# Kernel optimization log

Measured on AMD Instinct MI355X. Metric: run time of the kernel, lower is better.

The kernel has to match this reference:

```python
"""One inference step of a 2-layer hybrid streaming encoder trunk (Hymba-style parallel head groups).

Each layer: x += W_out[ retention_group(n) || shortconv_group(n) ] with n = RMSNorm(x), where both
head groups read slices of ONE combined input projection of n; then x += SqReLU-MLP(RMSNorm(x)).
A final RMSNorm is applied. Retention is multi-scale per-head exponential decay (RetNet), computed in
its chunkwise-recurrent form (chunks of CHUNK frames, scan over chunks) with rotary q/k and a
per-head group norm + swish output gate. The short-conv group computes B * conv3(C * h) with a causal
depthwise width-3 convolution.

Inputs:
  x_prompt   (BATCH, SEQ, D_MODEL)            first SEQ frames of BATCH new streams, positions 0..SEQ-1
  x_sample   (DEC_BATCH, DEC_SEQ, D_MODEL)     next frames of running streams, positions PAST_LEN..PAST_LEN+DEC_SEQ-1
  state_ret  (DEPTH, DEC_BATCH, N_RET_HEADS, RET_HEAD_DIM, RET_HEAD_DIM)  retention state after PAST_LEN frames
  state_conv (DEPTH, DEC_BATCH, CONV_K-1, CONV_WIDTH)   last 2 conv-input rows (C*h) of the past
  weights (stacked over DEPTH where per-layer).
Returns tuple:
  (y_prompt         (BATCH, SEQ, D_MODEL),
   y_sample         (DEC_BATCH, DEC_SEQ, D_MODEL),
   new_ret_prompt   (DEPTH, BATCH, N_RET_HEADS, RET_HEAD_DIM, RET_HEAD_DIM),
   new_conv_prompt  (DEPTH, BATCH, CONV_K-1, CONV_WIDTH),
   new_ret_sample   (DEPTH, DEC_BATCH, N_RET_HEADS, RET_HEAD_DIM, RET_HEAD_DIM),
   new_conv_sample  (DEPTH, DEC_BATCH, CONV_K-1, CONV_WIDTH))
"""
import jax, jax.numpy as jnp
from jax import lax

D_MODEL = 1024
BATCH = 8
SEQ = 4096
DEPTH = 2
DEC_BATCH = 16
DEC_SEQ = 16
PAST_LEN = 2048

CHUNK = 64
MIX_WIDTH = D_MODEL
RET_WIDTH = MIX_WIDTH // 2
CONV_WIDTH = MIX_WIDTH - RET_WIDTH
N_RET_HEADS = 4
RET_HEAD_DIM = RET_WIDTH // N_RET_HEADS
CONV_K = 3
D_FF = 4 * D_MODEL
ROPE_BASE = 10000.0
RMS_EPS = 1e-6
GN_EPS = 1e-5
IN_COLS = 4 * RET_WIDTH + 3 * CONV_WIDTH
SPLITS = [RET_WIDTH, 2 * RET_WIDTH, 3 * RET_WIDTH, 4 * RET_WIDTH,
          4 * RET_WIDTH + CONV_WIDTH, 4 * RET_WIDTH + 2 * CONV_WIDTH]


def rms_norm(x, w):
    xf = x.astype(jnp.float32)
    y = xf * lax.rsqrt(jnp.mean(xf * xf, axis=-1, keepdims=True) + RMS_EPS)
    return (y * w.astype(jnp.float32)).astype(x.dtype)


def retention_log_decay():
    return jnp.log(1.0 - jnp.exp2(-5.0 - jnp.arange(N_RET_HEADS, dtype=jnp.float32)))


def rope(x, pos):
    half = RET_HEAD_DIM // 2
    inv = ROPE_BASE ** (-jnp.arange(half, dtype=jnp.float32) / half)
    ang = pos.astype(jnp.float32)[:, None] * inv[None, :]
    cos = jnp.cos(ang)[None, :, None, :]
    sin = jnp.sin(ang)[None, :, None, :]
    x1, x2 = x[..., :half], x[..., half:]
    return jnp.concatenate([x1 * cos - x2 * sin, x1 * sin + x2 * cos], axis=-1)


def retention_chunkwise(q, k, v, r0, chunk):
    """o_n = sum_{m<=n} gamma^(n-m) (q_n . k_m) v_m, via chunkwise recurrence.
    q, k, v (B, L, H, d) float32; r0 (B, H, d, d). Returns o (B, L, H, d), final state."""
    b, l, h, d = q.shape
    nc = l // chunk

    def to_chunks(t):
        return t.reshape(b, nc, chunk, h, d).transpose(1, 0, 3, 2, 4)

    lg = retention_log_decay()
    idx = jnp.arange(chunk, dtype=jnp.float32)
    diff = idx[:, None] - idx[None, :]
    causal = diff >= 0
    dmat = jnp.where(causal[None], jnp.exp(jnp.where(causal, diff, 0.0)[None] * lg[:, None, None]), 0.0)
    q_dec = jnp.exp((idx[None, :] + 1.0) * lg[:, None])
    k_dec = jnp.exp((chunk - 1.0 - idx[None, :]) * lg[:, None])
    chunk_dec = jnp.exp(chunk * lg)

    def step(r, qkv):
        qc, kc, vc = qkv
        s = jnp.einsum('bhnd,bhmd->bhnm', qc, kc) * dmat[None]
        o = (jnp.einsum('bhnm,bhmv->bhnv', s, vc)
             + jnp.einsum('bhnd,bhdv->bhnv', qc * q_dec[None, :, :, None], r))
        r = (r * chunk_dec[None, :, None, None]
             + jnp.einsum('bhmd,bhmv->bhdv', kc * k_dec[None, :, :, None], vc))
        return r, o

    r_final, o = lax.scan(step, r0, (to_chunks(q), to_chunks(k), to_chunks(v)))
    o = o.transpose(1, 0, 3, 2, 4).reshape(b, l, h, d)
    return o, r_final


def hybrid_layer(x, pos, r0, conv_buf, chunk, ln1_w, w_in, conv_w, ret_norm_w, w_out,
                 ln2_w, w_up, w_down):
    b, l, _ = x.shape
    n = rms_norm(x, ln1_w)
    proj = n @ w_in
    q, k, v, g, gate_b, gate_c, hc = jnp.split(proj, SPLITS, axis=-1)

    shp = (b, l, N_RET_HEADS, RET_HEAD_DIM)
    qf = rope(q.reshape(shp).astype(jnp.float32), pos)
    kf = rope(k.reshape(shp).astype(jnp.float32), pos) * (RET_HEAD_DIM ** -0.5)
    vf = v.reshape(shp).astype(jnp.float32)
    o, r_new = retention_chunkwise(qf, kf, vf, r0.astype(jnp.float32), chunk)
    mu = jnp.mean(o, axis=-1, keepdims=True)
    oc = o - mu
    o = oc * lax.rsqrt(jnp.mean(oc * oc, axis=-1, keepdims=True) + GN_EPS)
    o = o.reshape(b, l, RET_WIDTH) * ret_norm_w.astype(jnp.float32)
    ret_out = (jax.nn.silu(g.astype(jnp.float32)) * o).astype(x.dtype)

    u = gate_c * hc
    padded = jnp.concatenate([conv_buf.astype(u.dtype), u], axis=1)
    z = padded[:, 0:l] * conv_w[:, 0]
    for j in range(1, CONV_K):
        z = z + padded[:, j:j + l] * conv_w[:, j]
    conv_out = gate_b * z
    new_buf = padded[:, l:]

    x = x + jnp.concatenate([ret_out, conv_out], axis=-1) @ w_out

    h2 = rms_norm(x, ln2_w)
    x = x + jnp.square(jax.nn.relu(h2 @ w_up)) @ w_down
    return x, r_new, new_buf


def setup_inputs(seed: int = 0) -> dict:
    key = jax.random.key(seed)
    ks = jax.random.split(key, 13)
    f32 = jnp.float32
    nrm = jax.random.normal
    return {
        "x_prompt": nrm(ks[0], (BATCH, SEQ, D_MODEL), f32),
        "x_sample": nrm(ks[1], (DEC_BATCH, DEC_SEQ, D_MODEL), f32),
        "state_ret": 0.1 * nrm(ks[2], (DEPTH, DEC_BATCH, N_RET_HEADS, RET_HEAD_DIM, RET_HEAD_DIM), f32),
        "state_conv": nrm(ks[3], (DEPTH, DEC_BATCH, CONV_K - 1, CONV_WIDTH), f32),
        "ln1_w": 1.0 + 0.02 * nrm(ks[4], (DEPTH, D_MODEL), f32),
        "w_in": nrm(ks[5], (DEPTH, D_MODEL, IN_COLS), f32) * D_MODEL ** -0.5,
        "conv_w": nrm(ks[6], (DEPTH, CONV_WIDTH, CONV_K), f32) * CONV_K ** -0.5,
        "ret_norm_w": 1.0 + 0.02 * nrm(ks[7], (DEPTH, RET_WIDTH), f32),
        "w_out": nrm(ks[8], (DEPTH, MIX_WIDTH, D_MODEL), f32) * MIX_WIDTH ** -0.5,
        "ln2_w": 1.0 + 0.02 * nrm(ks[9], (DEPTH, D_MODEL), f32),
        "w_mlp_up": nrm(ks[10], (DEPTH, D_MODEL, D_FF), f32) * D_MODEL ** -0.5,
        "w_mlp_down": nrm(ks[11], (DEPTH, D_FF, D_MODEL), f32) * D_FF ** -0.5,
        "ln_f_w": 1.0 + 0.02 * nrm(ks[12], (D_MODEL,), f32),
    }


def reference(x_prompt, x_sample, state_ret, state_conv, ln1_w, w_in, conv_w, ret_norm_w,
              w_out, ln2_w, w_mlp_up, w_mlp_down, ln_f_w):
    b_p, l_p, _ = x_prompt.shape
    b_s, l_s, _ = x_sample.shape
    pos_p = jnp.arange(l_p)
    pos_s = PAST_LEN + jnp.arange(l_s)
    chunk_p = min(CHUNK, l_p)
    chunk_s = l_s

    xp, xs = x_prompt, x_sample
    ret_p, conv_p, ret_s, conv_s = [], [], [], []
    for i in range(DEPTH):
        r0_p = jnp.zeros((b_p, N_RET_HEADS, RET_HEAD_DIM, RET_HEAD_DIM), jnp.float32)
        buf0_p = jnp.zeros((b_p, CONV_K - 1, CONV_WIDTH), x_prompt.dtype)
        xp, rp, bp = hybrid_layer(xp, pos_p, r0_p, buf0_p, chunk_p, ln1_w[i], w_in[i], conv_w[i],
                                  ret_norm_w[i], w_out[i], ln2_w[i], w_mlp_up[i], w_mlp_down[i])
        xs, rs, bs = hybrid_layer(xs, pos_s, state_ret[i], state_conv[i], chunk_s, ln1_w[i], w_in[i],
                                  conv_w[i], ret_norm_w[i], w_out[i], ln2_w[i], w_mlp_up[i],
                                  w_mlp_down[i])
        ret_p.append(rp)
        conv_p.append(bp)
        ret_s.append(rs)
        conv_s.append(bs)

    y_prompt = rms_norm(xp, ln_f_w)
    y_sample = rms_norm(xs, ln_f_w)
    new_ret_prompt = jnp.stack(ret_p).astype(state_ret.dtype)
    new_conv_prompt = jnp.stack(conv_p).astype(state_conv.dtype)
    new_ret_sample = jnp.stack(ret_s).astype(state_ret.dtype)
    new_conv_sample = jnp.stack(conv_s).astype(state_conv.dtype)
    return (y_prompt, y_sample, new_ret_prompt, new_conv_prompt, new_ret_sample, new_conv_sample)
```

## Files before the change

kernel.hip:

```cpp
#include <hip/hip_runtime.h>
#include <hip/hip_cooperative_groups.h>
#include <cstdio>
#include <cstdint>
namespace cg = cooperative_groups;
namespace pg8 {
#define PG8_LAS __attribute__((address_space(3)))
typedef unsigned short bf16_t;
typedef short bf16x8 __attribute__((ext_vector_type(8)));
typedef float f32x4 __attribute__((ext_vector_type(4)));
typedef unsigned u32x4 __attribute__((ext_vector_type(4)));
constexpr int BM = 256, BK = 64, HALF = 128, HTB = HALF * BK * 2  , STAGE_BYTES = 8 * HTB, NXCD = 8, WGM = 8;

__host__ __device__ __forceinline__ int lds_byte(int r, int c) { const int st = (r >> 4) * 2 + (c >> 5), rr = r & 15, cc = c & 31, ob = rr * 64 + cc * 2; return st * 1024 + (ob ^ (((ob >> 9) & 1) << 5)); }
__host__ __device__ __forceinline__ void stage_rc(int b, int& R, int& C) { const int st = b / 1024, sb = b % 1024, swz = sb ^ (((sb >> 9) & 1) << 5); R = (st >> 1) * 16 + swz / 64; C = (st & 1) * 32 + (swz % 64) / 2; }
__host__ __device__ __forceinline__ int perm32(int rho) { const int n = rho >> 4, i = rho & 15; return 8 * (i >> 2) + 4 * n + (i & 3); }

struct Unit { int pm, pn; };
struct Gemm { const bf16_t* A; const bf16_t* Bt; int M, N, K, Kloop; };

struct StaticOrder {
    int nM, nN, nwg, G, c;
    __host__ __device__ __forceinline__ void init(int M, int N, int G_, int c_) { nM = M / BM; nN = N / BM; nwg = nM * nN; G = G_; c = c_; }
    __host__ __device__ __forceinline__ void map(int L, int& pm, int& pn) const {
        int wgid = L; { const int q = nwg / NXCD, r = nwg % NXCD, xcd = wgid % NXCD, off = wgid / NXCD; wgid = (xcd < r ? xcd * (q + 1) : r * (q + 1) + (xcd - r) * q) + off; }
        const int nig = WGM * nN, gid = wgid / nig, fm = gid * WGM, gsz = (nM - fm) < WGM ? (nM - fm) : WGM;
        pm = fm + ((wgid % nig) % gsz); pn = (wgid % nig) / gsz;
    }
    __host__ __device__ __forceinline__ bool next(int i, Unit& u) const {
        const long L = (long)i * G + c; if (L >= nwg) return false;
        int wgid = (int)L; { const int q = nwg / NXCD, r = nwg % NXCD, xcd = wgid % NXCD, off = wgid / NXCD; wgid = (xcd < r ? xcd * (q + 1) : r * (q + 1) + (xcd - r) * q) + off; }
        const int nig = WGM * nN, gid = wgid / nig, fm = gid * WGM, gsz = (nM - fm) < WGM ? (nM - fm) : WGM;
        u.pm = fm + ((wgid % nig) % gsz); u.pn = (wgid % nig) / gsz; return true;
    }
    __device__ __forceinline__ void a_ready(const Unit&) const {}
    __device__ __forceinline__ void done(const Unit&) const {}
};

__device__ __forceinline__ unsigned cvt_pk_bf16(float lo, float hi) { unsigned r; asm volatile("v_cvt_pk_bf16_f32 %0, %1, %2" : "=v"(r) : "v"(lo), "v"(hi)); return r; }
typedef float f32x2 __attribute__((ext_vector_type(2)));

constexpr int DM = 1024, NBATCH = 8, SEQ = 4096, DEPTH = 2, DBATCH = 16, DSEQ = 16, PAST = 2048;
constexpr int MP = NBATCH * SEQ, MS = DBATCH * DSEQ, MT = MP + MS;
constexpr int NIN = 3584, DFF = 4096, LDP = 3072;
constexpr float RMS_EPS = 1e-6f, GN_EPS = 1e-5f;

__device__ __forceinline__ void store8bf(bf16_t* p, const f32x4 a, const f32x4 b) {
    u32x4 w; w.x = cvt_pk_bf16(a[0], a[1]); w.y = cvt_pk_bf16(a[2], a[3]); w.z = cvt_pk_bf16(b[0], b[1]); w.w = cvt_pk_bf16(b[2], b[3]);
    *(u32x4*)p = w;
}
__device__ __forceinline__ float row_rstd(const float* ssp, int r) {
    const f32x4* sp = (const f32x4*)(ssp + (size_t)r * 16);
    const f32x4 s0 = sp[0], s1 = sp[1], s2 = sp[2], s3 = sp[3];
    const f32x4 s = (s0 + s1) + (s2 + s3);
    const float tot = (s[0] + s[1]) + (s[2] + s[3]);
    return __builtin_amdgcn_rsqf(tot * (1.0f / DM) + RMS_EPS);
}
__device__ __forceinline__ float silu_f(float x) { return x * __builtin_amdgcn_rcpf(1.0f + __builtin_amdgcn_exp2f(-1.4426950408889634f * x)); }

struct EpiIn {
    static constexpr bool PERM = true, AFTER_DRAIN = false;
    bf16_t* proj; const float* ssp; const float* rcos; const float* rsin; float* nconv_p; float* nconv_s;
    __device__ __forceinline__ void operator()(f32x4 (&acc)[2][2][4][2], const Unit& u, int wr, int wc, int fr, int fq) const {
        const int pn = u.pn, tcol = wc * 32 + 8 * fq;
#pragma unroll
        for (int ai = 0; ai < 2; ++ai)
#pragma unroll
            for (int m = 0; m < 4; ++m) {
                const int r = u.pm * BM + ai * HALF + wr * 64 + m * 16 + fr;
                const float rs = row_rstd(ssp, r);
                const f32x4 a0 = acc[ai][0][m][0] * rs, a1 = acc[ai][0][m][1] * rs, b0 = acc[ai][1][m][0] * rs, b1 = acc[ai][1][m][1] * rs;
                bf16_t* prow = proj + (size_t)r * LDP;
                if (pn < 4) {
                    const int pos = r < MP ? (r & (SEQ - 1)) : PAST + (r & (DSEQ - 1));
                    const int i0 = 32 * (wc & 1) + 8 * fq;
                    const f32x4 c0 = *(const f32x4*)(rcos + pos * 64 + i0), c1 = *(const f32x4*)(rcos + pos * 64 + i0 + 4);
                    const f32x4 s0 = *(const f32x4*)(rsin + pos * 64 + i0), s1 = *(const f32x4*)(rsin + pos * 64 + i0 + 4);
                    const f32x4 o10 = a0 * c0 - b0 * s0, o11 = a1 * c1 - b1 * s1, o20 = a0 * s0 + b0 * c0, o21 = a1 * s1 + b1 * c1;
                    const int dcol = (pn < 2 ? 0 : 512) + 128 * (2 * (pn & 1) + (wc >> 1)) + i0;
                    store8bf(prow + dcol, o10, o11); store8bf(prow + dcol + 64, o20, o21);
                } else if (pn < 10) {
                    f32x4 x0 = a0, x1 = a1, y0 = b0, y1 = b1;
                    if (pn == 6 || pn == 7) {
#pragma unroll
                        for (int e = 0; e < 4; ++e) { x0[e] = silu_f(x0[e]); x1[e] = silu_f(x1[e]); y0[e] = silu_f(y0[e]); y1[e] = silu_f(y1[e]); }
                    }
                    const int dcol = 256 * pn + tcol;
                    store8bf(prow + dcol, x0, x1); store8bf(prow + dcol + 128, y0, y1);
                } else {
                    const f32x4 u0 = a0 * b0, u1 = a1 * b1;
                    const int cc = 128 * (pn - 10) + tcol;
                    store8bf(prow + 2560 + cc, u0, u1);
                    if (r < MP) { const int t = r & (SEQ - 1); if (t >= SEQ - 2) { float* d = nconv_p + (size_t)((r >> 12) * 2 + (t - (SEQ - 2))) * 512 + cc; *(f32x4*)d = u0; *(f32x4*)(d + 4) = u1; } }
                    else { const int t = r & (DSEQ - 1); if (t >= DSEQ - 2) { float* d = nconv_s + (size_t)(((r - MP) >> 4) * 2 + (t - (DSEQ - 2))) * 512 + cc; *(f32x4*)d = u0; *(f32x4*)(d + 4) = u1; } }
                }
            }
    }
};
struct EpiRes {
    static constexpr bool PERM = false, AFTER_DRAIN = false;
    const float* xs_main; const float* xs_tail; float* X; bf16_t* xb; float* ssp;
    __device__ __forceinline__ void operator()(f32x4 (&acc)[2][2][4][2], const Unit& u, int wr, int wc, int fr, int fq) const {
        typedef unsigned u32x2v __attribute__((ext_vector_type(2)));
#pragma unroll
        for (int ai = 0; ai < 2; ++ai)
#pragma unroll
            for (int m = 0; m < 4; ++m) {
                const int r = u.pm * BM + ai * HALF + wr * 64 + m * 16 + fr;
                const float* xs = r < MP ? xs_main + (size_t)r * DM : xs_tail + (size_t)(r - MP) * DM;
                float ss = 0.f;
#pragma unroll
                for (int bj = 0; bj < 2; ++bj)
#pragma unroll
                    for (int n = 0; n < 2; ++n) {
                        const int c = u.pn * BM + bj * HALF + wc * 32 + n * 16 + 4 * fq;
                        const f32x4 v = *(const f32x4*)(xs + c) + acc[ai][bj][m][n];
                        *(f32x4*)(X + (size_t)r * DM + c) = v;
                        u32x2v w; w.x = cvt_pk_bf16(v[0], v[1]); w.y = cvt_pk_bf16(v[2], v[3]);
                        *(u32x2v*)(xb + (size_t)r * DM + c) = w;
                        ss += (v[0] * v[0] + v[1] * v[1]) + (v[2] * v[2] + v[3] * v[3]);
                    }
                ss += __shfl_xor(ss, 16); ss += __shfl_xor(ss, 32);
                if (fq == 0) ssp[(size_t)r * 16 + 4 * u.pn + wc] = ss;
            }
    }
};
struct EpiUp {
    static constexpr bool PERM = true, AFTER_DRAIN = false;
    bf16_t* H; const float* ssp;
    __device__ __forceinline__ void operator()(f32x4 (&acc)[2][2][4][2], const Unit& u, int wr, int wc, int fr, int fq) const {
#pragma unroll
        for (int ai = 0; ai < 2; ++ai)
#pragma unroll
            for (int m = 0; m < 4; ++m) {
                const int r = u.pm * BM + ai * HALF + wr * 64 + m * 16 + fr;
                const float rs = row_rstd(ssp, r);
                bf16_t* hrow = H + (size_t)r * DFF + u.pn * BM + wc * 32 + 8 * fq;
#pragma unroll
                for (int bj = 0; bj < 2; ++bj) {
                    f32x4 v0 = acc[ai][bj][m][0] * rs, v1 = acc[ai][bj][m][1] * rs;
#pragma unroll
                    for (int e = 0; e < 4; ++e) { const float p = fmaxf(v0[e], 0.f), q = fmaxf(v1[e], 0.f); v0[e] = p * p; v1[e] = q * q; }
                    store8bf(hrow + bj * HALF, v0, v1);
                }
            }
    }
};

struct SliceOrder {
    int first, nN, c;
    __device__ __forceinline__ bool next(int i, Unit& u) const { const int idx = c - first; u.pm = MP / BM; u.pn = idx; return i == 0 && idx >= 0 && idx < nN; }
    __device__ __forceinline__ void a_ready(const Unit&) const {}
    __device__ __forceinline__ void done(const Unit&) const {}
};
__device__ __forceinline__ void ld16_coh(const f32x4* p, f32x4 (&t)[16]) {
    const f32x4 *p0 = p, *p1 = p + 256, *p2 = p + 512, *p3 = p + 768;
    asm volatile(
        "global_load_dwordx4 %0, %16, off sc1\n\tglobal_load_dwordx4 %1, %16, off offset:1024 sc1\n\tglobal_load_dwordx4 %2, %16, off offset:2048 sc1\n\tglobal_load_dwordx4 %3, %16, off offset:3072 sc1\n\t"
        "global_load_dwordx4 %4, %17, off sc1\n\tglobal_load_dwordx4 %5, %17, off offset:1024 sc1\n\tglobal_load_dwordx4 %6, %17, off offset:2048 sc1\n\tglobal_load_dwordx4 %7, %17, off offset:3072 sc1\n\t"
        "global_load_dwordx4 %8, %18, off sc1\n\tglobal_load_dwordx4 %9, %18, off offset:1024 sc1\n\tglobal_load_dwordx4 %10, %18, off offset:2048 sc1\n\tglobal_load_dwordx4 %11, %18, off offset:3072 sc1\n\t"
        "global_load_dwordx4 %12, %19, off sc1\n\tglobal_load_dwordx4 %13, %19, off offset:1024 sc1\n\tglobal_load_dwordx4 %14, %19, off offset:2048 sc1\n\tglobal_load_dwordx4 %15, %19, off offset:3072 sc1\n\t"
        "s_waitcnt vmcnt(0)"
        : "=&v"(t[0]), "=&v"(t[1]), "=&v"(t[2]), "=&v"(t[3]), "=&v"(t[4]), "=&v"(t[5]), "=&v"(t[6]), "=&v"(t[7]),
          "=&v"(t[8]), "=&v"(t[9]), "=&v"(t[10]), "=&v"(t[11]), "=&v"(t[12]), "=&v"(t[13]), "=&v"(t[14]), "=&v"(t[15])
        : "v"(p0), "v"(p1), "v"(p2), "v"(p3) : "memory");
}
template <class E> struct SplitEpi {
    static constexpr bool PERM = E::PERM, AFTER_DRAIN = false;
    E e; float* part; unsigned* cnt; int slice, nsl;
    __device__ __forceinline__ void operator()(f32x4 (&acc)[2][2][4][2], const Unit& u, int wr, int wc, int fr, int fq) const {
        const int wid = wr * 4 + wc, lane = fq * 16 + fr;
        f32x4* base = (f32x4*)part + (size_t)(u.pn * 8 + wid) * 32 * 64 + lane;
        const size_t sstride = (size_t)16 * 8 * 32 * 64;
        f32x4* dst = base + (size_t)slice * sstride;
#pragma unroll
        for (int q = 0; q < 32; ++q) asm volatile("global_store_dwordx4 %0, %1, off sc1\n\ts_nop 2" :: "v"(dst + q * 64), "v"(acc[q >> 4][(q >> 3) & 1][(q >> 1) & 3][q & 1]) : "memory");
        asm volatile("s_waitcnt vmcnt(0)" ::: "memory");
        unsigned old = 0u;
        if (lane == 0) old = __hip_atomic_fetch_add(cnt + u.pn * 8 + wid, 1u, __ATOMIC_RELAXED, __HIP_MEMORY_SCOPE_AGENT);
        old = (unsigned)__builtin_amdgcn_readfirstlane((int)old);
        if (old + 1u == (unsigned)nsl) {
            __builtin_amdgcn_fence(__ATOMIC_ACQUIRE, "agent");
#pragma unroll
            for (int q = 0; q < 32; ++q) acc[q >> 4][(q >> 3) & 1][(q >> 1) & 3][q & 1] = (f32x4){0.f, 0.f, 0.f, 0.f};
#pragma unroll 1
            for (int sl = 0; sl < nsl; ++sl) {
                const f32x4* src = base + (size_t)sl * sstride;
#pragma unroll
                for (int hb = 0; hb < 2; ++hb) {
                    f32x4 t[16]; ld16_coh(src + hb * 16 * 64, t);
#pragma unroll
                    for (int i = 0; i < 16; ++i) { const int q = hb * 16 + i; acc[q >> 4][(q >> 3) & 1][(q >> 1) & 3][q & 1] += t[i]; }
                }
            }
            e(acc, u, wr, wc, fr, fq);
        }
    }
};
template <class Epi, class Sched, bool ALIGN_EPI = false, bool SP2 = false>
__device__ __forceinline__ void gemm_phase(PG8_LAS unsigned char* lds, const Gemm g, const Sched& S, const Epi& E) {
    int tid_o = threadIdx.x; asm volatile("" : "+v"(tid_o));
    const int tid = tid_o, wid = __builtin_amdgcn_readfirstlane(tid >> 6), lane = tid & 63, wr = wid >> 2, wc = wid & 3, fr = lane & 15, fq = lane >> 4;
    const int K = g.K, nt = g.Kloop / BK;
    unsigned voffA[2], voffB[2];
// ... 297 lines not shown
            }
        }
        {
            bf16x8 vt[2];
#pragma unroll
            for (int kb = 0; kb < 2; ++kb) vt[kb] = frag(lds + R_VT, 16 * w + j, ST, ig, kb);
#pragma unroll
            for (int dt = 0; dt < 8; ++dt) {
                R[dt] = R[dt] * cdec;
#pragma unroll
                for (int kb = 0; kb < 2; ++kb) R[dt] = mma(frag(lds + R_KT, 16 * dt + j, ST, ig, kb), vt[kb], R[dt]);
            }
        }
        if (full && c + 1 < nchunks) {
#pragma unroll
            for (int dt = 0; dt < 8; ++dt) { u32x2 p; p.x = pk2(R[dt][0], R[dt][1]); p.y = pk2(R[dt][2], R[dt][3]); *(LAS u32x2*)(lds + R_RT + (16 * w + j) * SQ + (16 * dt + 4 * ig) * 2) = p; }
        }
        __syncthreads();
        if (full) {
            const f32x4 gw = *(const f32x4*)(gnw + h * 128 + 16 * w + 4 * ig);
#pragma unroll
            for (int nt = 0; nt < 4; ++nt) {
                const int n = 16 * nt + j;
                if (n < CL) {
                    const LAS f32x4* sp = (const LAS f32x4*)(lds + R_ST + n * 64);
                    const f32x4 p0 = sp[0], p1 = sp[1], p2 = sp[2], p3 = sp[3];
                    const float s1 = (p0[0] + p0[2]) + (p1[0] + p1[2]) + (p2[0] + p2[2]) + (p3[0] + p3[2]);
                    const float s2 = (p0[1] + p0[3]) + (p1[1] + p1[3]) + (p2[1] + p2[3]) + (p3[1] + p3[3]);
                    const float mean = s1 * (1.0f / 128.0f);
                    const float var = fmaxf(s2 * (1.0f / 128.0f) - mean * mean, 0.f);
                    const float rstd = __builtin_amdgcn_rsqf(var + pg8::GN_EPS);
                    const size_t row = (size_t)(row0 + c * 64 + n);
                    const u32x2 sg = *(const u32x2*)(proj + row * LDP + 1536 + h * 128 + 16 * w + 4 * ig);
                    const float g0 = bf2f(sg.x & 0xffffu), g1 = bf2f(sg.x >> 16), g2 = bf2f(sg.y & 0xffffu), g3 = bf2f(sg.y >> 16);
                    u32x2 p;
                    p.x = pk2((o[nt][0] - mean) * rstd * gw[0] * g0, (o[nt][1] - mean) * rstd * gw[1] * g1);
                    p.y = pk2((o[nt][2] - mean) * rstd * gw[2] * g2, (o[nt][3] - mean) * rstd * gw[3] * g3);
                    *(u32x2*)(mix + row * DM + h * 128 + 16 * w + 4 * ig) = p;
                }
            }
        }
    }
#undef RET_LOAD
    if (rdst) {
#pragma unroll
        for (int dt = 0; dt < 8; ++dt)
#pragma unroll
            for (int t = 0; t < 4; ++t) rdst[(16 * dt + 4 * ig + t) * 128 + 16 * w + j] = R[dt][t];
    }
    __syncthreads();
}
__device__ __forceinline__ float head_lg2(int h) { return h == 0 ? -0.04580368961312479f : h == 1 ? -0.02272007650008353f : h == 2 ? -0.011315313227834146f : -0.005646563141142063f; }

__device__ __forceinline__ void conv_phase(const bf16_t* proj, bf16_t* mix, const float* conv_w  , const float* sconv  , int gtid, int nthr) {
    const int nitems = (MT / 16) * 64;
    for (int it = gtid; it < nitems; it += nthr) {
        const int co = it & 63, rb = it >> 6, r0 = rb * 16, c0 = co * 8;
        float w0[8], w1[8], w2[8], um2[8], um1[8];
#pragma unroll
        for (int e = 0; e < 8; ++e) { w0[e] = conv_w[(c0 + e) * 3 + 0]; w1[e] = conv_w[(c0 + e) * 3 + 1]; w2[e] = conv_w[(c0 + e) * 3 + 2]; }
        const bool seq_start = r0 < MP ? ((r0 & (SEQ - 1)) == 0) : true;
        if (seq_start) {
            if (r0 < MP) {
#pragma unroll
                for (int e = 0; e < 8; ++e) { um2[e] = 0.f; um1[e] = 0.f; }
            } else {
                const float* sb = sconv + (size_t)((r0 - MP) >> 4) * 1024 + c0;
#pragma unroll
                for (int e = 0; e < 8; ++e) { um2[e] = sb[e]; um1[e] = sb[512 + e]; }
            }
        } else {
            const u32x4 a = *(const u32x4*)(proj + (size_t)(r0 - 2) * LDP + 2560 + c0), b = *(const u32x4*)(proj + (size_t)(r0 - 1) * LDP + 2560 + c0);
#pragma unroll
            for (int e = 0; e < 4; ++e) { um2[2 * e] = bf2f(a[e] & 0xffffu); um2[2 * e + 1] = bf2f(a[e] >> 16); um1[2 * e] = bf2f(b[e] & 0xffffu); um1[2 * e + 1] = bf2f(b[e] >> 16); }
        }
#pragma unroll 4
        for (int i = 0; i < 16; ++i) {
            const size_t row = (size_t)(r0 + i);
            const u32x4 uu = *(const u32x4*)(proj + row * LDP + 2560 + c0), bb = *(const u32x4*)(proj + row * LDP + 2048 + c0);
            float res[8];
#pragma unroll
            for (int e = 0; e < 4; ++e) {
                const float u0 = bf2f(uu[e] & 0xffffu), u1 = bf2f(uu[e] >> 16), b0 = bf2f(bb[e] & 0xffffu), b1 = bf2f(bb[e] >> 16);
                res[2 * e] = b0 * (w0[2 * e] * um2[2 * e] + w1[2 * e] * um1[2 * e] + w2[2 * e] * u0);
                res[2 * e + 1] = b1 * (w0[2 * e + 1] * um2[2 * e + 1] + w1[2 * e + 1] * um1[2 * e + 1] + w2[2 * e + 1] * u1);
                um2[2 * e] = um1[2 * e]; um1[2 * e] = u0; um2[2 * e + 1] = um1[2 * e + 1]; um1[2 * e + 1] = u1;
            }
            u32x4 o; o.x = pk2(res[0], res[1]); o.y = pk2(res[2], res[3]); o.z = pk2(res[4], res[5]); o.w = pk2(res[6], res[7]);
            *(u32x4*)(mix + row * DM + 512 + c0) = o;
        }
    }
}

__device__ __forceinline__ void conv_weight(const float* W, int K, int N, bf16_t* Wt, const float* ksc, int mode, int gtid, int nthr) {
    const int nitems = (K / 8) * N;
    for (int it = gtid; it < nitems; it += nthr) {
        const int ko = it / N, np = it - ko * N, k0 = ko * 8;
        int col = np; float cs = 1.f;
        if (mode == 1) {
            const int pn = np >> 8, bj = (np >> 7) & 1, t = np & 127;
            if (pn < 4) { col = (pn < 2 ? 0 : 512) + 128 * (2 * (pn & 1) + (t >> 6)) + 64 * bj + (t & 63); if (pn >= 2) cs = 0.08838834764831845f; }
            else if (pn >= 10) col = (bj ? 3072 : 2560) + 128 * (pn - 10) + t;
        }
        float v[8];
#pragma unroll
        for (int e = 0; e < 8; ++e) v[e] = W[(size_t)(k0 + e) * N + col] * (ksc ? ksc[k0 + e] : 1.f) * cs;
        u32x4 o; o.x = pk2(v[0], v[1]); o.y = pk2(v[2], v[3]); o.z = pk2(v[4], v[5]); o.w = pk2(v[6], v[7]);
        *(u32x4*)(Wt + (size_t)np * K + k0) = o;
    }
}
__device__ __forceinline__ float wave_sum(float v) {
#pragma unroll
    for (int o = 1; o < 64; o <<= 1) v += __shfl_xor(v, o);
    return v;
}

struct Args { const float* in[13]; float* out; unsigned char* ws; };

__global__ void __launch_bounds__(NTHR, 2) hymba_fwd(Args args) {
    extern __shared__ __attribute__((aligned(16))) unsigned char lds_raw[];
    LAS unsigned char* lds = (LAS unsigned char*)lds_raw;
    cg::grid_group grid = cg::this_grid();
    const int tid = threadIdx.x, lane = tid & 63, wave = __builtin_amdgcn_readfirstlane(tid >> 6);
    const int G = gridDim.x, bx = blockIdx.x;
    const int gtid = bx * NTHR + tid, nthr = G * NTHR, gw = bx * 8 + wave, ngw = G * 8;
    unsigned char* ws = args.ws;
    const float* x_prompt = args.in[0]; const float* x_sample = args.in[1]; const float* state_ret = args.in[2]; const float* state_conv = args.in[3];
    const float* ln1_w = args.in[4]; const float* w_in = args.in[5]; const float* conv_w = args.in[6]; const float* ret_norm_w = args.in[7];
    const float* w_out = args.in[8]; const float* ln2_w = args.in[9]; const float* w_up = args.in[10]; const float* w_dn = args.in[11]; const float* ln_f_w = args.in[12];
    float* out = args.out;
    bf16_t* WtIn = (bf16_t*)(ws + WS_WIN); bf16_t* WtOut = (bf16_t*)(ws + WS_WOUT); bf16_t* WtUp = (bf16_t*)(ws + WS_WUP); bf16_t* WtDn = (bf16_t*)(ws + WS_WDN);
    float* rcos = (float*)(ws + WS_COS); float* rsin = (float*)(ws + WS_SIN); float* ssp = (float*)(ws + WS_SSP); float* sseg = (float*)(ws + WS_SSEG);
    bf16_t* xb = (bf16_t*)(ws + WS_XB); bf16_t* proj = (bf16_t*)(ws + WS_PROJ); bf16_t* mix = (bf16_t*)(ws + WS_MIX); bf16_t* Hb = (bf16_t*)(ws + WS_H);
    unsigned* ctl = (unsigned*)(ws + WS_CTL); float* part = (float*)(ws + WS_PART);
    volatile LAS unsigned* MISC = (volatile LAS unsigned*)(lds + 131072 + 512);
    if (tid < 64) MISC[tid] = 0u;
    if (bx == 0) { for (int i = tid; i < CTL_WORDS; i += NTHR) ctl[i] = 0u; }
    __syncthreads();
    int kslice = 256; asm volatile("" : "+s"(kslice));
    float* X = out;

#pragma unroll 1
    for (int l = 0; l < DEPTH; ++l) {
        conv_weight(w_in + (size_t)l * DM * NIN, DM, NIN, WtIn + (size_t)l * NIN * DM, ln1_w + l * DM, 1, gtid, nthr);
        conv_weight(w_out + (size_t)l * DM * DM, DM, DM, WtOut + (size_t)l * DM * DM, nullptr, 0, gtid, nthr);
        conv_weight(w_up + (size_t)l * DM * DFF, DM, DFF, WtUp + (size_t)l * DFF * DM, ln2_w + l * DM, 0, gtid, nthr);
        conv_weight(w_dn + (size_t)l * DFF * DM, DFF, DM, WtDn + (size_t)l * DM * DFF, nullptr, 0, gtid, nthr);
    }
    for (int it = gtid; it < SEQ * 64; it += nthr) {
        const int pos = it >> 6, i = it & 63;
        const float inv = ex2(-(float)i * (13.287712379549449f / 64.0f));
        const float ang = (float)pos * inv;
        const double rev = (double)ang * 0.15915494309189535;
        const float fr = (float)(rev - __builtin_floor(rev));
        rcos[it] = __builtin_amdgcn_cosf(fr); rsin[it] = __builtin_amdgcn_sinf(fr);
    }
    for (int r = gw; r < MT; r += ngw) {
        const float* xr = r < MP ? x_prompt + (size_t)r * DM : x_sample + (size_t)(r - MP) * DM;
        float s = 0.f;
#pragma unroll
        for (int q = 0; q < 4; ++q) {
            const f32x4 v = *(const f32x4*)(xr + 256 * q + 4 * lane);
            u32x2 p; p.x = pk2(v[0], v[1]); p.y = pk2(v[2], v[3]);
            *(u32x2*)(xb + (size_t)r * DM + 256 * q + 4 * lane) = p;
            s += (v[0] * v[0] + v[1] * v[1]) + (v[2] * v[2] + v[3] * v[3]);
        }
        s = wave_sum(s);
        if (lane < 16) ssp[(size_t)r * 16 + lane] = lane == 0 ? s : 0.f;
    }
    grid.sync();
    XcdBarrier bar = xcd_barrier_post(ctl, MISC + 8);

#pragma unroll 1
    for (int l = 0; l < DEPTH; ++l) {
        {
            const bf16_t* Bw = WtIn + (size_t)l * NIN * DM;
            pg8::EpiIn E{proj, ssp, rcos, rsin, out + O_CONVP + (size_t)l * NBATCH * 1024, out + O_CONVS + (size_t)l * DBATCH * 1024};
            { pg8::Gemm g{xb, Bw, MP, NIN, DM, DM}; pg8::StaticOrder S; S.init(MP, NIN, G, bx); pg8::gemm_phase<pg8::EpiIn, pg8::StaticOrder, true, true>(lds, g, S, E); }
#pragma unroll 1
            for (int s = 0; s < DM / 256; ++s) {
                pg8::Gemm g{xb + s * 256, Bw + s * 256, MT, NIN, DM, kslice}; pg8::SliceOrder S{s * (NIN / 256), NIN / 256, bx};
                pg8::SplitEpi<pg8::EpiIn> E2{E, part, ctl + CW_CNT + (l * 4 + 0) * 128, s, DM / 256};
                pg8::gemm_phase<pg8::SplitEpi<pg8::EpiIn>, pg8::SliceOrder, false, true>(lds, g, S, E2);
            }
        }
        xcd_barrier(bar);
        for (int it = bx; it < 288; it += G) {
            if (it < 224) {
                const int b = it / 28, rem = it - b * 28, h = rem / 7, sg = rem - h * 7;
                ret_item(lds, proj, mix, b * SEQ + sg * 512, 8, 64, h, head_lg2(h), false, 0, nullptr, 0, sseg + (size_t)((b * 4 + h) * 8 + sg) * 16384, nullptr);
            } else {
                const int si = it - 224, b = si >> 2, h = si & 3;
                ret_item(lds, proj, mix, MP + b * DSEQ, 1, DSEQ, h, head_lg2(h), true, 2, state_ret + (size_t)((l * DBATCH + b) * 4 + h) * 16384, 0,
                         out + O_RETS + (size_t)((l * DBATCH + b) * 4 + h) * 16384, ret_norm_w + l * 512);
            }
        }
        conv_phase(proj, mix, conv_w + (size_t)l * 512 * 3, state_conv + (size_t)l * DBATCH * 1024, gtid, nthr);
        xcd_barrier(bar);
        for (int it = bx; it < 256; it += G) {
            const int b = it >> 5, h = (it >> 3) & 3, sg = it & 7;
            ret_item(lds, proj, mix, b * SEQ + sg * 512, 8, 64, h, head_lg2(h), true, sg > 0 ? 1 : 0, sseg + (size_t)((b * 4 + h) * 8) * 16384, sg,
                     sg == 7 ? out + O_RETP + (size_t)((l * NBATCH + b) * 4 + h) * 16384 : nullptr, ret_norm_w + l * 512);
        }
        xcd_barrier(bar);
        {
            const bf16_t* Bw = WtOut + (size_t)l * DM * DM;
            pg8::EpiRes E{l == 0 ? x_prompt : X, l == 0 ? x_sample : X + (size_t)MP * DM, X, xb, ssp};
            { pg8::Gemm g{mix, Bw, MP, DM, DM, DM}; pg8::StaticOrder S; S.init(MP, DM, G, bx); pg8::gemm_phase<pg8::EpiRes, pg8::StaticOrder, true, true>(lds, g, S, E); }
#pragma unroll 1
            for (int s = 0; s < DM / 256; ++s) {
                pg8::Gemm g{mix + s * 256, Bw + s * 256, MT, DM, DM, kslice}; pg8::SliceOrder S{s * (DM / 256), DM / 256, bx};
                pg8::SplitEpi<pg8::EpiRes> E2{E, part, ctl + CW_CNT + (l * 4 + 1) * 128, s, DM / 256};
                pg8::gemm_phase<pg8::SplitEpi<pg8::EpiRes>, pg8::SliceOrder, false, true>(lds, g, S, E2);
            }
        }
        xcd_barrier(bar);
        {
            const bf16_t* Bw = WtUp + (size_t)l * DFF * DM;
            pg8::EpiUp E{Hb, ssp};
            { pg8::Gemm g{xb, Bw, MP, DFF, DM, DM}; pg8::StaticOrder S; S.init(MP, DFF, G, bx); pg8::gemm_phase<pg8::EpiUp, pg8::StaticOrder, true, true>(lds, g, S, E); }
#pragma unroll 1
            for (int s = 0; s < DM / 256; ++s) {
                pg8::Gemm g{xb + s * 256, Bw + s * 256, MT, DFF, DM, kslice}; pg8::SliceOrder S{s * (DFF / 256), DFF / 256, bx};
                pg8::SplitEpi<pg8::EpiUp> E2{E, part, ctl + CW_CNT + (l * 4 + 2) * 128, s, DM / 256};
                pg8::gemm_phase<pg8::SplitEpi<pg8::EpiUp>, pg8::SliceOrder, false, true>(lds, g, S, E2);
            }
        }
        xcd_barrier(bar);
        {
            const bf16_t* Bw = WtDn + (size_t)l * DM * DFF;
            pg8::EpiRes E{X, X + (size_t)MP * DM, X, xb, ssp};
            { pg8::Gemm g{Hb, Bw, MP, DM, DFF, DFF}; pg8::StaticOrder S; S.init(MP, DM, G, bx); pg8::gemm_phase<pg8::EpiRes, pg8::StaticOrder, true, true>(lds, g, S, E); }
#pragma unroll 1
            for (int s = 0; s < 4; ++s) {
                pg8::Gemm g{Hb + s * 1024, Bw + s * 1024, MT, DM, DFF, 4 * kslice}; pg8::SliceOrder S{s * (DM / 256), DM / 256, bx};
                pg8::SplitEpi<pg8::EpiRes> E2{E, part, ctl + CW_CNT + (l * 4 + 3) * 128, s, 4};
                pg8::gemm_phase<pg8::SplitEpi<pg8::EpiRes>, pg8::SliceOrder, false, true>(lds, g, S, E2);
            }
        }
        xcd_barrier(bar);
    }
    for (int r = gw; r < MT; r += ngw) {
        const float rs = pg8::row_rstd(ssp, r);
        float* xr = X + (size_t)r * DM;
#pragma unroll
        for (int q = 0; q < 4; ++q) {
            const f32x4 v = *(const f32x4*)(xr + 256 * q + 4 * lane), wv = *(const f32x4*)(ln_f_w + 256 * q + 4 * lane);
            *(f32x4*)(xr + 256 * q + 4 * lane) = v * rs * wv;
        }
    }
}

extern "C" void kernel_launch(void* const* d_in, const int* in_sizes, int n_in, void* d_out, int out_size, void* d_ws, size_t ws_size, hipStream_t stream) {
    static int grid = 0;
    if (grid == 0) {
        int dev = 0, cus = 0, per_cu = 0;
        if (n_in != 13 || ws_size < WS_END) { fprintf(stderr, "kernel_launch: unexpected n_in %d / ws_size %zu (need %zu)\n", n_in, ws_size, (size_t)WS_END); grid = -1; return; }
        hipGetDevice(&dev);
        hipDeviceGetAttribute(&cus, hipDeviceAttributeMultiprocessorCount, dev);
        hipFuncSetAttribute((const void*)hymba_fwd, hipFuncAttributeMaxDynamicSharedMemorySize, LDS_BYTES);
        hipOccupancyMaxActiveBlocksPerMultiprocessor(&per_cu, (const void*)hymba_fwd, NTHR, LDS_BYTES);
        if (per_cu < 1) { fprintf(stderr, "kernel_launch: occupancy query says %d blocks/CU\n", per_cu); per_cu = 1; }
        (void)hipGetLastError();
        grid = cus;
    }
    if (grid < 0) return;
    Args a{};
    for (int i = 0; i < 13; ++i) a.in[i] = (const float*)d_in[i];
    a.out = (float*)d_out; a.ws = (unsigned char*)d_ws;
    void* kargs[] = {&a};
    hipError_t e = hipLaunchCooperativeKernel((const void*)hymba_fwd, dim3(grid), dim3(NTHR), kargs, LDS_BYTES, stream);
    if (e != hipSuccess) fprintf(stderr, "cooperative launch failed: %s (grid %d)\n", hipGetErrorString(e), grid);
}
```

Before: 2.704 ms.

## Precompute per-tile RMS rstd into LDS and compute rotary on the fly

Adds a prepass before the input and up-projection GEMM phases that reduces the per-row sum-of-squares partials into rstd values for every tile this block will process, and stores them in LDS. The epilogues then read rstd from LDS instead of re-reducing 16 floats from global memory per row. Rotary cos/sin tables are dropped: angles are computed inline with exp2, fract, sin and cos, which removes the table-building loop and the global loads. The residual epilogue is restructured to batch its x loads ahead of use, and some thread-index math is rematerialized. Inline angle computation in fp32 with fract may differ slightly in precision from the previous double-precision table, and the prepass adds a syncthreads per phase.

```diff
diff --git a/kernel.hip b/kernel.hip
--- a/kernel.hip
+++ b/kernel.hip
@@ -15,7 +15,7 @@
 __host__ __device__ __forceinline__ void stage_rc(int b, int& R, int& C) { const int st = b / 1024, sb = b % 1024, swz = sb ^ (((sb >> 9) & 1) << 5); R = (st >> 1) * 16 + swz / 64; C = (st & 1) * 32 + (swz % 64) / 2; }
 __host__ __device__ __forceinline__ int perm32(int rho) { const int n = rho >> 4, i = rho & 15; return 8 * (i >> 2) + 4 * n + (i & 3); }
 
-struct Unit { int pm, pn; };
+struct Unit { int pm, pn, idx; };
 struct Gemm { const bf16_t* A; const bf16_t* Bt; int M, N, K, Kloop; };
 
 struct StaticOrder {
@@ -30,7 +30,7 @@
         const long L = (long)i * G + c; if (L >= nwg) return false;
         int wgid = (int)L; { const int q = nwg / NXCD, r = nwg % NXCD, xcd = wgid % NXCD, off = wgid / NXCD; wgid = (xcd < r ? xcd * (q + 1) : r * (q + 1) + (xcd - r) * q) + off; }
         const int nig = WGM * nN, gid = wgid / nig, fm = gid * WGM, gsz = (nM - fm) < WGM ? (nM - fm) : WGM;
-        u.pm = fm + ((wgid % nig) % gsz); u.pn = (wgid % nig) / gsz; return true;
+        u.pm = fm + ((wgid % nig) % gsz); u.pn = (wgid % nig) / gsz; u.idx = i; return true;
     }
     __device__ __forceinline__ void a_ready(const Unit&) const {}
     __device__ __forceinline__ void done(const Unit&) const {}
@@ -59,41 +59,63 @@
 
 struct EpiIn {
     static constexpr bool PERM = true, AFTER_DRAIN = false;
-    bf16_t* proj; const float* ssp; const float* rcos; const float* rsin; float* nconv_p; float* nconv_s;
+    bf16_t* proj; const PG8_LAS float* rbuf; float* nconv_p; float* nconv_s;
     __device__ __forceinline__ void operator()(f32x4 (&acc)[2][2][4][2], const Unit& u, int wr, int wc, int fr, int fq) const {
         const int pn = u.pn, tcol = wc * 32 + 8 * fq;
-#pragma unroll
-        for (int ai = 0; ai < 2; ++ai)
-#pragma unroll
-            for (int m = 0; m < 4; ++m) {
-                const int r = u.pm * BM + ai * HALF + wr * 64 + m * 16 + fr;
-                const float rs = row_rstd(ssp, r);
-                const f32x4 a0 = acc[ai][0][m][0] * rs, a1 = acc[ai][0][m][1] * rs, b0 = acc[ai][1][m][0] * rs, b1 = acc[ai][1][m][1] * rs;
-                bf16_t* prow = proj + (size_t)r * LDP;
-                if (pn < 4) {
-                    const int pos = r < MP ? (r & (SEQ - 1)) : PAST + (r & (DSEQ - 1));
-                    const int i0 = 32 * (wc & 1) + 8 * fq;
-                    const f32x4 c0 = *(const f32x4*)(rcos + pos * 64 + i0), c1 = *(const f32x4*)(rcos + pos * 64 + i0 + 4);
-                    const f32x4 s0 = *(const f32x4*)(rsin + pos * 64 + i0), s1 = *(const f32x4*)(rsin + pos * 64 + i0 + 4);
-                    const f32x4 o10 = a0 * c0 - b0 * s0, o11 = a1 * c1 - b1 * s1, o20 = a0 * s0 + b0 * c0, o21 = a1 * s1 + b1 * c1;
-                    const int dcol = (pn < 2 ? 0 : 512) + 128 * (2 * (pn & 1) + (wc >> 1)) + i0;
-                    store8bf(prow + dcol, o10, o11); store8bf(prow + dcol + 64, o20, o21);
-                } else if (pn < 10) {
-                    f32x4 x0 = a0, x1 = a1, y0 = b0, y1 = b1;
-                    if (pn == 6 || pn == 7) {
-#pragma unroll
-                        for (int e = 0; e < 4; ++e) { x0[e] = silu_f(x0[e]); x1[e] = silu_f(x1[e]); y0[e] = silu_f(y0[e]); y1[e] = silu_f(y1[e]); }
+        const PG8_LAS float* rb = rbuf + u.idx * BM + wr * 64 + fr;
+        if (pn < 4) {
+            const int i0 = 32 * (wc & 1) + 8 * fq;
+            float ir[8];
+#pragma unroll
+            for (int e = 0; e < 8; ++e) ir[e] = __builtin_amdgcn_exp2f(-(float)(i0 + e) * (13.287712379549449f / 64.0f)) * 0.15915494309189535f;
+            const int dcol = (pn < 2 ? 0 : 512) + 128 * (2 * (pn & 1) + (wc >> 1)) + i0;
+#pragma unroll
+            for (int ai = 0; ai < 2; ++ai)
+#pragma unroll
+                for (int m = 0; m < 4; ++m) {
+                    const int r = u.pm * BM + ai * HALF + wr * 64 + m * 16 + fr;
+                    const float rs = rb[ai * HALF + m * 16];
+                    float fp = (float)(r < MP ? (r & (SEQ - 1)) : PAST + (r & (DSEQ - 1)));
+                    asm volatile("" : "+v"(fp) :: "memory");
+                    f32x4 o1[2], o2[2];
+#pragma unroll
+                    for (int n = 0; n < 2; ++n)
+#pragma unroll
+                        for (int e = 0; e < 4; ++e) {
+                            const float rev = fp * ir[4 * n + e], f = __builtin_amdgcn_fractf(rev);
+                            const float c = __builtin_amdgcn_cosf(f), s = __builtin_amdgcn_sinf(f);
+                            const float x1 = acc[ai][0][m][n][e] * rs, x2 = acc[ai][1][m][n][e] * rs;
+                            o1[n][e] = x1 * c - x2 * s; o2[n][e] = x1 * s + x2 * c;
+                        }
+                    bf16_t* prow = proj + (size_t)r * LDP + dcol;
+                    store8bf(prow, o1[0], o1[1]); store8bf(prow + 64, o2[0], o2[1]);
+                }
+        } else {
+#pragma unroll
+            for (int ai = 0; ai < 2; ++ai)
+#pragma unroll
+                for (int m = 0; m < 4; ++m) {
+                    const int r = u.pm * BM + ai * HALF + wr * 64 + m * 16 + fr;
+                    const float rs = rb[ai * HALF + m * 16];
+                    const f32x4 a0 = acc[ai][0][m][0] * rs, a1 = acc[ai][0][m][1] * rs, b0 = acc[ai][1][m][0] * rs, b1 = acc[ai][1][m][1] * rs;
+                    bf16_t* prow = proj + (size_t)r * LDP;
+                    if (pn < 10) {
+                        f32x4 x0 = a0, x1 = a1, y0 = b0, y1 = b1;
+                        if (pn == 6 || pn == 7) {
+#pragma unroll
+                            for (int e = 0; e < 4; ++e) { x0[e] = silu_f(x0[e]); x1[e] = silu_f(x1[e]); y0[e] = silu_f(y0[e]); y1[e] = silu_f(y1[e]); }
+                        }
+                        const int dcol = 256 * pn + tcol;
+                        store8bf(prow + dcol, x0, x1); store8bf(prow + dcol + 128, y0, y1);
+                    } else {
+                        const f32x4 u0 = a0 * b0, u1 = a1 * b1;
+                        const int cc = 128 * (pn - 10) + tcol;
+                        store8bf(prow + 2560 + cc, u0, u1);
+                        if (r < MP) { const int t = r & (SEQ - 1); if (t >= SEQ - 2) { float* d = nconv_p + (size_t)((r >> 12) * 2 + (t - (SEQ - 2))) * 512 + cc; *(f32x4*)d = u0; *(f32x4*)(d + 4) = u1; } }
+                        else { const int t = r & (DSEQ - 1); if (t >= DSEQ - 2) { float* d = nconv_s + (size_t)(((r - MP) >> 4) * 2 + (t - (DSEQ - 2))) * 512 + cc; *(f32x4*)d = u0; *(f32x4*)(d + 4) = u1; } }
                     }
-                    const int dcol = 256 * pn + tcol;
-                    store8bf(prow + dcol, x0, x1); store8bf(prow + dcol + 128, y0, y1);
-                } else {
-                    const f32x4 u0 = a0 * b0, u1 = a1 * b1;
-                    const int cc = 128 * (pn - 10) + tcol;
-                    store8bf(prow + 2560 + cc, u0, u1);
-                    if (r < MP) { const int t = r & (SEQ - 1); if (t >= SEQ - 2) { float* d = nconv_p + (size_t)((r >> 12) * 2 + (t - (SEQ - 2))) * 512 + cc; *(f32x4*)d = u0; *(f32x4*)(d + 4) = u1; } }
-                    else { const int t = r & (DSEQ - 1); if (t >= DSEQ - 2) { float* d = nconv_s + (size_t)(((r - MP) >> 4) * 2 + (t - (DSEQ - 2))) * 512 + cc; *(f32x4*)d = u0; *(f32x4*)(d + 4) = u1; } }
                 }
-            }
+        }
     }
 };
 struct EpiRes {
@@ -101,19 +123,29 @@
     const float* xs_main; const float* xs_tail; float* X; bf16_t* xb; float* ssp;
     __device__ __forceinline__ void operator()(f32x4 (&acc)[2][2][4][2], const Unit& u, int wr, int wc, int fr, int fq) const {
         typedef unsigned u32x2v __attribute__((ext_vector_type(2)));
-#pragma unroll
-        for (int ai = 0; ai < 2; ++ai)
-#pragma unroll
-            for (int m = 0; m < 4; ++m) {
-                const int r = u.pm * BM + ai * HALF + wr * 64 + m * 16 + fr;
-                const float* xs = r < MP ? xs_main + (size_t)r * DM : xs_tail + (size_t)(r - MP) * DM;
+        const int cb = u.pn * BM + wc * 32 + 4 * fq;
+#pragma unroll
+        for (int g = 0; g < 4; ++g) {
+            const int ai = g >> 1, mb = (g & 1) * 2;
+            const int r0 = u.pm * BM + ai * HALF + wr * 64 + mb * 16 + fr;
+            const float* xs = (r0 < MP ? xs_main + (size_t)r0 * DM : xs_tail + (size_t)(r0 - MP) * DM) + cb;
+            f32x4 xv[2][2][2];
+#pragma unroll
+            for (int m = 0; m < 2; ++m)
+#pragma unroll
+                for (int bj = 0; bj < 2; ++bj)
+#pragma unroll
+                    for (int n = 0; n < 2; ++n) xv[m][bj][n] = *(const f32x4*)(xs + (size_t)m * 16 * DM + bj * HALF + n * 16);
+#pragma unroll
+            for (int m = 0; m < 2; ++m) {
+                const int r = r0 + m * 16;
                 float ss = 0.f;
 #pragma unroll
                 for (int bj = 0; bj < 2; ++bj)
 #pragma unroll
                     for (int n = 0; n < 2; ++n) {
-                        const int c = u.pn * BM + bj * HALF + wc * 32 + n * 16 + 4 * fq;
-                        const f32x4 v = *(const f32x4*)(xs + c) + acc[ai][bj][m][n];
+                        const int c = cb + bj * HALF + n * 16;
+                        const f32x4 v = xv[m][bj][n] + acc[ai][bj][mb + m][n];
                         *(f32x4*)(X + (size_t)r * DM + c) = v;
                         u32x2v w; w.x = cvt_pk_bf16(v[0], v[1]); w.y = cvt_pk_bf16(v[2], v[3]);
                         *(u32x2v*)(xb + (size_t)r * DM + c) = w;
@@ -122,18 +154,21 @@
                 ss += __shfl_xor(ss, 16); ss += __shfl_xor(ss, 32);
                 if (fq == 0) ssp[(size_t)r * 16 + 4 * u.pn + wc] = ss;
             }
+            asm volatile("" ::: "memory");
+        }
     }
 };
 struct EpiUp {
     static constexpr bool PERM = true, AFTER_DRAIN = false;
-    bf16_t* H; const float* ssp;
+    bf16_t* H; const PG8_LAS float* rbuf;
     __device__ __forceinline__ void operator()(f32x4 (&acc)[2][2][4][2], const Unit& u, int wr, int wc, int fr, int fq) const {
+        const PG8_LAS float* rb = rbuf + u.idx * BM + wr * 64 + fr;
 #pragma unroll
         for (int ai = 0; ai < 2; ++ai)
 #pragma unroll
             for (int m = 0; m < 4; ++m) {
                 const int r = u.pm * BM + ai * HALF + wr * 64 + m * 16 + fr;
-                const float rs = row_rstd(ssp, r);
+                const float rs = rb[ai * HALF + m * 16];
                 bf16_t* hrow = H + (size_t)r * DFF + u.pn * BM + wc * 32 + 8 * fq;
 #pragma unroll
                 for (int bj = 0; bj < 2; ++bj) {
@@ -145,10 +180,22 @@
             }
     }
 };
-
+template <class Sched> __device__ __forceinline__ void rstd_prepass(PG8_LAS float* rbuf, const float* ssp, const Sched& S) {
+    int tid = threadIdx.x; asm volatile("" : "+v"(tid));
+    const int row = tid >> 1, half = tid & 1;
+    Unit u;
+    for (int i = 0; S.next(i, u); ++i) {
+        const f32x4* sp = (const f32x4*)(ssp + (size_t)(u.pm * BM + row) * 16 + half * 8);
+        const f32x4 a = sp[0], b = sp[1];
+        float t = ((a[0] + a[1]) + (a[2] + a[3])) + ((b[0] + b[1]) + (b[2] + b[3]));
+        t += __shfl_xor(t, 1);
+        if (half == 0) rbuf[i * BM + row] = __builtin_amdgcn_rsqf(t * (1.0f / DM) + RMS_EPS);
+    }
+    __syncthreads();
+}
 struct SliceOrder {
     int first, nN, c;
-    __device__ __forceinline__ bool next(int i, Unit& u) const { const int idx = c - first; u.pm = MP / BM; u.pn = idx; return i == 0 && idx >= 0 && idx < nN; }
+    __device__ __forceinline__ bool next(int i, Unit& u) const { const int idx = c - first; u.pm = MP / BM; u.pn = idx; u.idx = 0; return i == 0 && idx >= 0 && idx < nN; }
     __device__ __forceinline__ void a_ready(const Unit&) const {}
     __device__ __forceinline__ void done(const Unit&) const {}
 };
@@ -552,7 +599,9 @@
 }
 __device__ __forceinline__ float head_lg2(int h) { return h == 0 ? -0.04580368961312479f : h == 1 ? -0.02272007650008353f : h == 2 ? -0.011315313227834146f : -0.005646563141142063f; }
 
-__device__ __forceinline__ void conv_phase(const bf16_t* proj, bf16_t* mix, const float* conv_w  , const float* sconv  , int gtid, int nthr) {
+__device__ __forceinline__ void conv_phase(const bf16_t* proj, bf16_t* mix, const float* conv_w  , const float* sconv  , int bx_, int nthr) {
+    int tid_o = threadIdx.x; asm volatile("" : "+v"(tid_o));
+    const int gtid = bx_ * NTHR + tid_o;
     const int nitems = (MT / 16) * 64;
     for (int it = gtid; it < nitems; it += nthr) {
         const int co = it & 63, rb = it >> 6, r0 = rb * 16, c0 = co * 8;
@@ -630,7 +679,7 @@
     const float* w_out = args.in[8]; const float* ln2_w = args.in[9]; const float* w_up = args.in[10]; const float* w_dn = args.in[11]; const float* ln_f_w = args.in[12];
     float* out = args.out;
     bf16_t* WtIn = (bf16_t*)(ws + WS_WIN); bf16_t* WtOut = (bf16_t*)(ws + WS_WOUT); bf16_t* WtUp = (bf16_t*)(ws + WS_WUP); bf16_t* WtDn = (bf16_t*)(ws + WS_WDN);
-    float* rcos = (float*)(ws + WS_COS); float* rsin = (float*)(ws + WS_SIN); float* ssp = (float*)(ws + WS_SSP); float* sseg = (float*)(ws + WS_SSEG);
+    float* ssp = (float*)(ws + WS_SSP); float* sseg = (float*)(ws + WS_SSEG);
     bf16_t* xb = (bf16_t*)(ws + WS_XB); bf16_t* proj = (bf16_t*)(ws + WS_PROJ); bf16_t* mix = (bf16_t*)(ws + WS_MIX); bf16_t* Hb = (bf16_t*)(ws + WS_H);
     unsigned* ctl = (unsigned*)(ws + WS_CTL); float* part = (float*)(ws + WS_PART);
     volatile LAS unsigned* MISC = (volatile LAS unsigned*)(lds + 131072 + 512);
@@ -638,6 +687,7 @@
     if (bx == 0) { for (int i = tid; i < CTL_WORDS; i += NTHR) ctl[i] = 0u; }
     __syncthreads();
     int kslice = 256; asm volatile("" : "+s"(kslice));
+    LAS float* rbuf = (LAS float*)(lds + 131072 + 1024);
     float* X = out;
 
 #pragma unroll 1
@@ -647,14 +697,6 @@
         conv_weight(w_up + (size_t)l * DM * DFF, DM, DFF, WtUp + (size_t)l * DFF * DM, ln2_w + l * DM, 0, gtid, nthr);
         conv_weight(w_dn + (size_t)l * DFF * DM, DFF, DM, WtDn + (size_t)l * DM * DFF, nullptr, 0, gtid, nthr);
     }
-    for (int it = gtid; it < SEQ * 64; it += nthr) {
-        const int pos = it >> 6, i = it & 63;
-        const float inv = ex2(-(float)i * (13.287712379549449f / 64.0f));
-        const float ang = (float)pos * inv;
-        const double rev = (double)ang * 0.15915494309189535;
-        const float fr = (float)(rev - __builtin_floor(rev));
-        rcos[it] = __builtin_amdgcn_cosf(fr); rsin[it] = __builtin_amdgcn_sinf(fr);
-    }
     for (int r = gw; r < MT; r += ngw) {
         const float* xr = r < MP ? x_prompt + (size_t)r * DM : x_sample + (size_t)(r - MP) * DM;
         float s = 0.f;
@@ -675,11 +717,11 @@
     for (int l = 0; l < DEPTH; ++l) {
         {
             const bf16_t* Bw = WtIn + (size_t)l * NIN * DM;
-            pg8::EpiIn E{proj, ssp, rcos, rsin, out + O_CONVP + (size_t)l * NBATCH * 1024, out + O_CONVS + (size_t)l * DBATCH * 1024};
-            { pg8::Gemm g{xb, Bw, MP, NIN, DM, DM}; pg8::StaticOrder S; S.init(MP, NIN, G, bx); pg8::gemm_phase<pg8::EpiIn, pg8::StaticOrder, true, true>(lds, g, S, E); }
+            pg8::EpiIn E{proj, rbuf, out + O_CONVP + (size_t)l * NBATCH * 1024, out + O_CONVS + (size_t)l * DBATCH * 1024};
+            { pg8::Gemm g{xb, Bw, MP, NIN, DM, DM}; pg8::StaticOrder S; S.init(MP, NIN, G, bx); pg8::rstd_prepass(rbuf, ssp, S); pg8::gemm_phase<pg8::EpiIn, pg8::StaticOrder, true, true>(lds, g, S, E); }
 #pragma unroll 1
             for (int s = 0; s < DM / 256; ++s) {
-                pg8::Gemm g{xb + s * 256, Bw + s * 256, MT, NIN, DM, kslice}; pg8::SliceOrder S{s * (NIN / 256), NIN / 256, bx};
+                pg8::Gemm g{xb + s * 256, Bw + s * 256, MT, NIN, DM, kslice}; pg8::SliceOrder S{s * (NIN / 256), NIN / 256, bx}; pg8::rstd_prepass(rbuf, ssp, S);
                 pg8::SplitEpi<pg8::EpiIn> E2{E, part, ctl + CW_CNT + (l * 4 + 0) * 128, s, DM / 256};
                 pg8::gemm_phase<pg8::SplitEpi<pg8::EpiIn>, pg8::SliceOrder, false, true>(lds, g, S, E2);
             }
@@ -695,7 +737,7 @@
                          out + O_RETS + (size_t)((l * DBATCH + b) * 4 + h) * 16384, ret_norm_w + l * 512);
             }
         }
-        conv_phase(proj, mix, conv_w + (size_t)l * 512 * 3, state_conv + (size_t)l * DBATCH * 1024, gtid, nthr);
+        conv_phase(proj, mix, conv_w + (size_t)l * 512 * 3, state_conv + (size_t)l * DBATCH * 1024, bx, nthr);
         xcd_barrier(bar);
         for (int it = bx; it < 256; it += G) {
             const int b = it >> 5, h = (it >> 3) & 3, sg = it & 7;
@@ -717,11 +759,11 @@
         xcd_barrier(bar);
         {
             const bf16_t* Bw = WtUp + (size_t)l * DFF * DM;
-            pg8::EpiUp E{Hb, ssp};
-            { pg8::Gemm g{xb, Bw, MP, DFF, DM, DM}; pg8::StaticOrder S; S.init(MP, DFF, G, bx); pg8::gemm_phase<pg8::EpiUp, pg8::StaticOrder, true, true>(lds, g, S, E); }
+            pg8::EpiUp E{Hb, rbuf};
+            { pg8::Gemm g{xb, Bw, MP, DFF, DM, DM}; pg8::StaticOrder S; S.init(MP, DFF, G, bx); pg8::rstd_prepass(rbuf, ssp, S); pg8::gemm_phase<pg8::EpiUp, pg8::StaticOrder, true, true>(lds, g, S, E); }
 #pragma unroll 1
             for (int s = 0; s < DM / 256; ++s) {
-                pg8::Gemm g{xb + s * 256, Bw + s * 256, MT, DFF, DM, kslice}; pg8::SliceOrder S{s * (DFF / 256), DFF / 256, bx};
+                pg8::Gemm g{xb + s * 256, Bw + s * 256, MT, DFF, DM, kslice}; pg8::SliceOrder S{s * (DFF / 256), DFF / 256, bx}; pg8::rstd_prepass(rbuf, ssp, S);
                 pg8::SplitEpi<pg8::EpiUp> E2{E, part, ctl + CW_CNT + (l * 4 + 2) * 128, s, DM / 256};
                 pg8::gemm_phase<pg8::SplitEpi<pg8::EpiUp>, pg8::SliceOrder, false, true>(lds, g, S, E2);
             }
@@ -740,13 +782,15 @@
         }
         xcd_barrier(bar);
     }
-    for (int r = gw; r < MT; r += ngw) {
+    int tid2 = threadIdx.x; asm volatile("" : "+v"(tid2));
+    const int lane2 = tid2 & 63, gw2 = bx * 8 + __builtin_amdgcn_readfirstlane(tid2 >> 6);
+    for (int r = gw2; r < MT; r += ngw) {
         const float rs = pg8::row_rstd(ssp, r);
         float* xr = X + (size_t)r * DM;
 #pragma unroll
         for (int q = 0; q < 4; ++q) {
-            const f32x4 v = *(const f32x4*)(xr + 256 * q + 4 * lane), wv = *(const f32x4*)(ln_f_w + 256 * q + 4 * lane);
-            *(f32x4*)(xr + 256 * q + 4 * lane) = v * rs * wv;
+            const f32x4 v = *(const f32x4*)(xr + 256 * q + 4 * lane2), wv = *(const f32x4*)(ln_f_w + 256 * q + 4 * lane2);
+            *(f32x4*)(xr + 256 * q + 4 * lane2) = v * rs * wv;
         }
     }
 }
```

Result: faster. 2.548 ms (-5.8%).
